# Performance work log

Hardware: AMD Instinct MI355X
Metric: run time of the kernel (lower is better)

The kernel has to match this reference:

```python
import math
import jax, jax.numpy as jnp
from jax import lax
import numpy as np

D_MODEL = 1024
BATCH = 8
SEQ = 8192
DEPTH = 4
DEC_BATCH = 4
DEC_SEQ = 4096

D_GROUP = 512
N_MIXERS = 3
D_MIX = N_MIXERS * D_GROUP
D_FF = 2816
EPS = 1e-6
CONV_W = 4
CONV_LEFT = CONV_W // 2
CONV_RIGHT = CONV_W - 1 - CONV_LEFT
LRU_BLOCKS = 8
LRU_BLOCK = D_GROUP // LRU_BLOCKS
LRU_C = 8.0
SSD_HEADS = 8
SSD_HEAD_DIM = D_GROUP // SSD_HEADS
SSD_STATE = 64
SSD_GROUPS = 2
SSD_HPG = SSD_HEADS // SSD_GROUPS
SSD_CHUNK = 128
SSD_XBC = D_GROUP + 2 * SSD_GROUPS * SSD_STATE
RET_HEADS = 4
RET_HEAD_DIM = D_GROUP // RET_HEADS
RET_CHUNK = 128
ROPE_BASE = 10000.0
PROJ_SIZES = (D_GROUP, D_GROUP, D_GROUP, SSD_XBC, 2 * SSD_HEADS, D_GROUP, D_GROUP, D_GROUP, D_GROUP)
D_PROJ = 7 * D_GROUP + SSD_XBC + 2 * SSD_HEADS


def _rmsnorm(x, w):
    xf = x.astype(jnp.float32)
    xf = xf * lax.rsqrt(jnp.mean(xf * xf, axis=-1, keepdims=True) + EPS)
    return (xf * w.astype(jnp.float32)).astype(x.dtype)


def _swiglu(x, w_gu, w_down):
    g, u = jnp.split(x @ w_gu, 2, axis=-1)
    return (jax.nn.silu(g) * u) @ w_down


def _centred_dwconv(x, w, b):
    s = x.shape[1]
    xp = jnp.pad(x, ((0, 0), (CONV_LEFT, CONV_RIGHT), (0, 0)))
    out = b
    for tap in range(CONV_W):
        out = out + xp[:, tap:tap + s] * w[tap]
    return out


def _linear_scan(a, b, reverse):
    def combine(e1, e2):
        a1, b1 = e1
        a2, b2 = e2
        return a1 * a2, a2 * b1 + b2
    return lax.associative_scan(combine, (a, b), reverse=reverse, axis=1)[1]


def _rglru_group(xb, gate, conv_w, conv_b, w_a, b_a, w_i, b_i, lam):
    f32 = jnp.float32
    bsz, s, _ = xb.shape
    xc = _centred_dwconv(xb, conv_w, conv_b).astype(f32)
    xblk = xc.reshape(bsz, s, LRU_BLOCKS, LRU_BLOCK)
    h_sum = jnp.zeros_like(xc)
    for d, rev in ((0, False), (1, True)):
        r = jax.nn.sigmoid(jnp.einsum('bsni,nij->bsnj', xblk, w_a[d].astype(f32)).reshape(bsz, s, D_GROUP) + b_a[d].astype(f32))
        i = jax.nn.sigmoid(jnp.einsum('bsni,nij->bsnj', xblk, w_i[d].astype(f32)).reshape(bsz, s, D_GROUP) + b_i[d].astype(f32))
        log_a = -LRU_C * r * jax.nn.softplus(-lam[d].astype(f32))
        u = jnp.sqrt(-jnp.expm1(2.0 * log_a)) * (i * xc)
        h_sum = h_sum + _linear_scan(jnp.exp(log_a), u, rev)
    return h_sum * jax.nn.gelu(gate.astype(f32))


def _ssd_chunked(x, dt, a, bm, cm):
    bsz, s, h, p = x.shape
    L = SSD_CHUNK
    nc = s // L
    x = x.reshape(bsz, nc, L, SSD_GROUPS, SSD_HPG, p)
    dt = dt.reshape(bsz, nc, L, SSD_GROUPS, SSD_HPG)
    bm = bm.reshape(bsz, nc, L, SSD_GROUPS, SSD_STATE)
    cm = cm.reshape(bsz, nc, L, SSD_GROUPS, SSD_STATE)
    acum = jnp.cumsum(dt * a.reshape(SSD_GROUPS, SSD_HPG), axis=2)
    acum_t = jnp.moveaxis(acum, 2, -1)
    dt_t = jnp.moveaxis(dt, 2, -1)
    tril = jnp.tril(jnp.ones((L, L), dtype=bool))
    seg = acum_t[..., :, None] - acum_t[..., None, :]
    decay = jnp.exp(jnp.where(tril, seg, -jnp.inf))
    cb = jnp.einsum('bcign,bcjgn->bcgij', cm, bm)
    w = cb[:, :, :, None] * decay * dt_t[..., None, :]
    y_diag = jnp.einsum('bcgkij,bcjgkp->bcigkp', w, x)
    decay_states = jnp.exp(acum_t[..., -1:] - acum_t) * dt_t
    states = jnp.einsum('bcgkl,bclgn,bclgkp->bcgkpn', decay_states, bm, x)
    chunk_decay = jnp.exp(acum_t[..., -1])

    def step(carry, inp):
        st, ad = inp
        return carry * ad[..., None, None] + st, carry

    init = jnp.zeros((bsz, SSD_GROUPS, SSD_HPG, p, SSD_STATE), x.dtype)
    _, prev = lax.scan(step, init, (jnp.moveaxis(states, 1, 0), jnp.moveaxis(chunk_decay, 1, 0)))
    prev = jnp.moveaxis(prev, 0, 1)
    y_off = jnp.einsum('bclgn,bcgkpn,bcgkl->bclgkp', cm, prev, jnp.exp(acum_t))
    return (y_diag + y_off).reshape(bsz, s, h, p)


def _ssd_group(z, xbc, dt_raw, conv_w, conv_b, dt_bias, a_log, d_skip, norm_w):
    f32 = jnp.float32
    bsz, s, _ = xbc.shape
    nbc = SSD_GROUPS * SSD_STATE
    xbc = jax.nn.silu(_centred_dwconv(xbc, conv_w, conv_b).astype(f32))
    xs = xbc[..., :D_GROUP].reshape(bsz, s, SSD_HEADS, SSD_HEAD_DIM)
    bm = xbc[..., D_GROUP:D_GROUP + nbc].reshape(bsz, s, SSD_GROUPS, SSD_STATE)
    cm = xbc[..., D_GROUP + nbc:].reshape(bsz, s, SSD_GROUPS, SSD_STATE)
    dt = jax.nn.softplus(dt_raw.astype(f32).reshape(bsz, s, 2, SSD_HEADS) + dt_bias.astype(f32))
    a = -jnp.exp(a_log.astype(f32))
    flip = lambda t: jnp.flip(t, axis=1)
    y_f = _ssd_chunked(xs, dt[:, :, 0], a[0], bm, cm)
    y_b = flip(_ssd_chunked(flip(xs), flip(dt[:, :, 1]), a[1], flip(bm), flip(cm)))
    y = (y_f + y_b + d_skip.astype(f32)[:, None] * xs).reshape(bsz, s, D_GROUP)
    y = y * jax.nn.silu(z.astype(f32))
    y = y * lax.rsqrt(jnp.mean(y * y, axis=-1, keepdims=True) + EPS)
    return y * norm_w.astype(f32)


def _rope(t):
    s, d = t.shape[1], t.shape[-1]
    inv_freq = 1.0 / (ROPE_BASE ** (jnp.arange(0, d, 2, dtype=jnp.float32) / d))
    ang = jnp.arange(s, dtype=jnp.float32)[:, None] * inv_freq[None, :]
    cos = jnp.cos(ang)[None, :, None, :]
    sin = jnp.sin(ang)[None, :, None, :]
    t1, t2 = jnp.split(t, 2, axis=-1)
    return jnp.concatenate([t1 * cos - t2 * sin, t1 * sin + t2 * cos], axis=-1)


def _retention_group(q, k, v, g, norm_w):
    f32 = jnp.float32
    bsz, s, _ = q.shape
    L = RET_CHUNK
    nc = s // L
    shp = (bsz, s, RET_HEADS, RET_HEAD_DIM)
    cshp = (bsz, nc, L, RET_HEADS, RET_HEAD_DIM)
    q = _rope(q.astype(f32).reshape(shp)).reshape(cshp)
    k = (_rope(k.astype(f32).reshape(shp)) * RET_HEAD_DIM ** -0.5).reshape(cshp)
    v = v.astype(f32).reshape(cshp)
    log_gamma = jnp.log1p(-jnp.exp2(-5.0 - jnp.arange(RET_HEADS, dtype=f32)))
    pos = jnp.arange(L, dtype=f32)
    d_intra = jnp.exp(log_gamma[:, None, None] * jnp.abs(pos[:, None] - pos[None, :]))
    scores = jnp.einsum('bcihd,bcjhd->bchij', q, k) * d_intra
    y = jnp.einsum('bchij,bcjhe->bcihe', scores, v)
    kv_f = jnp.einsum('bclhd,bclhe,hl->bchde', k, v, jnp.exp(log_gamma[:, None] * (L - 1.0 - pos)[None]))
    kv_b = jnp.einsum('bclhd,bclhe,hl->bchde', k, v, jnp.exp(log_gamma[:, None] * pos[None]))
    cdec = jnp.exp(log_gamma * L)[:, None, None]

    def step(carry, kv):
        return carry * cdec + kv, carry

    init = jnp.zeros((bsz, RET_HEADS, RET_HEAD_DIM, RET_HEAD_DIM), f32)
    _, r_f = lax.scan(step, init, jnp.moveaxis(kv_f, 1, 0))
    _, r_b = lax.scan(step, init, jnp.moveaxis(kv_b, 1, 0), reverse=True)
    r_f = jnp.moveaxis(r_f, 0, 1)
    r_b = jnp.moveaxis(r_b, 0, 1)
    y = y + jnp.einsum('bclhd,bchde,hl->bclhe', q, r_f, jnp.exp(log_gamma[:, None] * (pos + 1.0)[None]))
    y = y + jnp.einsum('bclhd,bchde,hl->bclhe', q, r_b, jnp.exp(log_gamma[:, None] * (L - pos)[None]))
    y = y.reshape(shp)
    mu = jnp.mean(y, axis=-1, keepdims=True)
    var = jnp.mean(jnp.square(y - mu), axis=-1, keepdims=True)
    y = ((y - mu) * lax.rsqrt(var + EPS)).reshape(bsz, s, D_GROUP) * norm_w.astype(f32)
    return y * jax.nn.silu(g.astype(f32))


def _mixer(xn, l, p):
    offsets = [int(o) for o in np.cumsum(PROJ_SIZES)[:-1]]
    (lru_x, lru_gate, ssd_z, ssd_xbc, ssd_dt, ret_q, ret_k, ret_v, ret_g) = jnp.split(xn @ p['w_in'][l], offsets, axis=-1)
    y_lru = _rglru_group(lru_x, lru_gate, p['lru_conv_w'][l], p['lru_conv_b'][l], p['lru_w_a'][l], p['lru_b_a'][l], p['lru_w_i'][l], p['lru_b_i'][l], p['lru_lam'][l])
    y_ssd = _ssd_group(ssd_z, ssd_xbc, ssd_dt, p['ssd_conv_w'][l], p['ssd_conv_b'][l], p['ssd_dt_bias'][l], p['ssd_a_log'][l], p['ssd_d'][l], p['ssd_norm'][l])
    y_ret = _retention_group(ret_q, ret_k, ret_v, ret_g, p['ret_norm'][l])
    y = jnp.concatenate([y_lru, y_ssd, y_ret], axis=-1).astype(xn.dtype)
    return y @ p['w_out'][l]


def _trunk(x, p):
    for l in range(DEPTH):
        x = x + 0.5 * _swiglu(_rmsnorm(x, p['ffn1_norm'][l]), p['ffn1_w_gu'][l], p['ffn1_w_down'][l])
        x = x + _mixer(_rmsnorm(x, p['mix_norm'][l]), l, p)
        x = x + 0.5 * _swiglu(_rmsnorm(x, p['ffn2_norm'][l]), p['ffn2_w_gu'][l], p['ffn2_w_down'][l])
    return _rmsnorm(x, p['final_norm'])


def setup_inputs(seed: int = 0) -> dict:
    key = jax.random.key(seed)
    ks = jax.random.split(key, 26)
    f32 = jnp.float32

    def nrm(k, shape, scale):
        return jax.random.normal(k, shape, f32) * scale

    def gain(k, shape):
        return 1.0 + 0.02 * jax.random.normal(k, shape, f32)

    u = jax.random.uniform(ks[13], (DEPTH, 2, D_GROUP), f32, 0.9, 0.999)
    a0 = u ** (1.0 / LRU_C)
    dt0 = jnp.exp(jax.random.uniform(ks[16], (DEPTH, 2, SSD_HEADS), f32, math.log(1e-3), math.log(1e-1)))
    return {
        'x_prompt': jax.random.normal(ks[0], (BATCH, SEQ, D_MODEL), f32),
        'x_sample': jax.random.normal(ks[1], (DEC_BATCH, DEC_SEQ, D_MODEL), f32),
        'ffn1_norm': gain(ks[2], (DEPTH, D_MODEL)),
        'ffn1_w_gu': nrm(ks[3], (DEPTH, D_MODEL, 2 * D_FF), D_MODEL ** -0.5),
        'ffn1_w_down': nrm(ks[4], (DEPTH, D_FF, D_MODEL), D_FF ** -0.5),
        'mix_norm': gain(ks[5], (DEPTH, D_MODEL)),
        'w_in': nrm(ks[6], (DEPTH, D_MODEL, D_PROJ), D_MODEL ** -0.5),
        'lru_conv_w': nrm(ks[7], (DEPTH, CONV_W, D_GROUP), CONV_W ** -0.5),
        'lru_conv_b': nrm(ks[8], (DEPTH, D_GROUP), 0.02),
        'lru_w_a': nrm(ks[9], (DEPTH, 2, LRU_BLOCKS, LRU_BLOCK, LRU_BLOCK), LRU_BLOCK ** -0.5),
        'lru_b_a': nrm(ks[10], (DEPTH, 2, D_GROUP), 0.02),
        'lru_w_i': nrm(ks[11], (DEPTH, 2, LRU_BLOCKS, LRU_BLOCK, LRU_BLOCK), LRU_BLOCK ** -0.5),
        'lru_b_i': nrm(ks[12], (DEPTH, 2, D_GROUP), 0.02),
        'lru_lam': jnp.log(a0) - jnp.log1p(-a0),
        'ssd_conv_w': nrm(ks[14], (DEPTH, CONV_W, SSD_XBC), CONV_W ** -0.5),
        'ssd_conv_b': nrm(ks[15], (DEPTH, SSD_XBC), 0.02),
        'ssd_dt_bias': dt0 + jnp.log(-jnp.expm1(-dt0)),
        'ssd_a_log': jnp.log(jax.random.uniform(ks[17], (DEPTH, 2, SSD_HEADS), f32, 1.0, 16.0)),
        'ssd_d': gain(ks[18], (DEPTH, SSD_HEADS)),
# ... rest of the reference not shown
```

## Files before the change

### kernel.hip

```cpp
#include <hip/hip_runtime.h>
#include <hip/hip_cooperative_groups.h>
#include <cstdio>
#include <cstdint>
namespace cg = cooperative_groups;
namespace pg8 {
#define PG8_LAS __attribute__((address_space(3)))
typedef unsigned short bf16_t;
typedef short bf16x8 __attribute__((ext_vector_type(8)));
typedef float f32x4 __attribute__((ext_vector_type(4)));
typedef unsigned u32x4 __attribute__((ext_vector_type(4)));
constexpr int BM = 256, BK = 64, HALF = 128, HTB = HALF * BK * 2  , STAGE_BYTES = 8 * HTB, NXCD = 8, WGM = 8;

__host__ __device__ __forceinline__ int lds_byte(int r, int c) { const int st = (r >> 4) * 2 + (c >> 5), rr = r & 15, cc = c & 31, ob = rr * 64 + cc * 2; return st * 1024 + (ob ^ (((ob >> 9) & 1) << 5)); }
__host__ __device__ __forceinline__ void stage_rc(int b, int& R, int& C) { const int st = b / 1024, sb = b % 1024, swz = sb ^ (((sb >> 9) & 1) << 5); R = (st >> 1) * 16 + swz / 64; C = (st & 1) * 32 + (swz % 64) / 2; }
__host__ __device__ __forceinline__ int perm32(int rho) { const int n = rho >> 4, i = rho & 15; return 8 * (i >> 2) + 4 * n + (i & 3); }

struct Unit { int pm, pn; };
struct Gemm { const bf16_t* A; const bf16_t* Bt; int M, N, K; };

struct StaticOrder {
    int nM, nN, nwg, G, c;
    __host__ __device__ void init(int M, int N, int G_, int c_) { nM = M / BM; nN = N / BM; nwg = nM * nN; G = G_; c = c_; }
    __host__ __device__ bool next(int i, Unit& u) const {
        const long L = (long)i * G + c; if (L >= nwg) return false;
// ... 188 lines not shown
    return v;
}
__device__ __forceinline__ float row_rs(const float* ssq, size_t row) {
    const f32x4 a = *(const f32x4*)(ssq + row * 16), b = *(const f32x4*)(ssq + row * 16 + 4), c = *(const f32x4*)(ssq + row * 16 + 8), d = *(const f32x4*)(ssq + row * 16 + 12);
    const float s = ((a[0] + a[1]) + (a[2] + a[3])) + ((b[0] + b[1]) + (b[2] + b[3])) + ((c[0] + c[1]) + (c[2] + c[3])) + ((d[0] + d[1]) + (d[2] + d[3]));
    return rsqrtf(s * (1.0f / DM) + EPSN);
}
__device__ __forceinline__ int launder_tid() { int t = threadIdx.x; asm volatile("" : "+v"(t)); return t; }
#define MFMA16(a, b, c) __builtin_amdgcn_mfma_f32_16x16x32_bf16((a), (b), (c), 0, 0, 0)
__device__ __forceinline__ bf16x8 ldfrag(const LAS bf16* p) { return *(const LAS bf16x8*)p; }

struct EpiGU {
    static constexpr bool PERM = true, AFTER_DRAIN = false;
    bf16* H; const float* ssq;
    __device__ __forceinline__ void operator()(const pg8::f32x4 (&acc)[2][2][4][2], const pg8::Unit& u, int wr, int wc, int fr, int fq) const {
        const int row0 = u.pm * 256 + wr * 64 + fr, col0 = u.pn * 128 + wc * 32 + 8 * fq;
#pragma unroll
        for (int ai = 0; ai < 2; ++ai)
#pragma unroll
            for (int m = 0; m < 4; ++m) {
                const size_t row = (size_t)(row0 + ai * 128 + m * 16);
                const float rs = row_rs(ssq, row);
                const pg8::f32x4 g0 = acc[ai][0][m][0] * rs, g1 = acc[ai][0][m][1] * rs, u0 = acc[ai][1][m][0] * rs, u1 = acc[ai][1][m][1] * rs;
                u32x4 w;
                w.x = pk2(siluf(g0[0]) * u0[0], siluf(g0[1]) * u0[1]); w.y = pk2(siluf(g0[2]) * u0[2], siluf(g0[3]) * u0[3]);
                w.z = pk2(siluf(g1[0]) * u1[0], siluf(g1[1]) * u1[1]); w.w = pk2(siluf(g1[2]) * u1[2], siluf(g1[3]) * u1[3]);
                *(u32x4*)(H + row * DFF + col0) = w;
                asm volatile("" ::: "memory");
            }
    }
};
struct EpiProj {
    static constexpr bool PERM = true, AFTER_DRAIN = false;
    bf16* P; const float* ssq; int row_off;
    __device__ __forceinline__ void operator()(const pg8::f32x4 (&acc)[2][2][4][2], const pg8::Unit& u, int wr, int wc, int fr, int fq) const {
        const int row0 = u.pm * 256 + wr * 64 + fr, col0 = u.pn * 256 + wc * 32 + 8 * fq;
#pragma unroll
        for (int ai = 0; ai < 2; ++ai)
#pragma unroll
            for (int m = 0; m < 4; ++m) {
                const size_t row = (size_t)(row0 + ai * 128 + m * 16);
                const float rs = row_rs(ssq, row + row_off);
#pragma unroll
                for (int bj = 0; bj < 2; ++bj) {
                    const pg8::f32x4 v0 = acc[ai][bj][m][0] * rs, v1 = acc[ai][bj][m][1] * rs;
                    u32x4 w; w.x = pk2(v0[0], v0[1]); w.y = pk2(v0[2], v0[3]); w.z = pk2(v1[0], v1[1]); w.w = pk2(v1[2], v1[3]);
                    *(u32x4*)(P + row * PLD + col0 + bj * 128) = w;
                }
                asm volatile("" ::: "memory");
            }
    }
};
struct EpiRes {
    static constexpr bool PERM = true, AFTER_DRAIN = false;
    float* X; bf16* XB; float* ssq; float coef; int row_off;
    __device__ __forceinline__ void operator()(const pg8::f32x4 (&acc)[2][2][4][2], const pg8::Unit& u, int wr, int wc, int fr, int fq) const {
        const int row0 = row_off + u.pm * 256 + wr * 64 + fr, col0 = u.pn * 256 + wc * 32 + 8 * fq;
#pragma unroll
        for (int ai = 0; ai < 2; ++ai)
#pragma unroll
            for (int m = 0; m < 4; ++m) {
                const size_t row = (size_t)(row0 + ai * 128 + m * 16);
                float s = 0.f;
#pragma unroll
                for (int bj = 0; bj < 2; ++bj) {
                    float* xp = X + row * DM + col0 + bj * 128;
                    pg8::f32x4 x0 = *(const pg8::f32x4*)xp, x1 = *(const pg8::f32x4*)(xp + 4);
                    x0 += acc[ai][bj][m][0] * coef; x1 += acc[ai][bj][m][1] * coef;
                    *(pg8::f32x4*)xp = x0; *(pg8::f32x4*)(xp + 4) = x1;
                    s += (x0[0] * x0[0] + x0[1] * x0[1]) + (x0[2] * x0[2] + x0[3] * x0[3]) + (x1[0] * x1[0] + x1[1] * x1[1]) + (x1[2] * x1[2] + x1[3] * x1[3]);
                    u32x4 w; w.x = pk2(x0[0], x0[1]); w.y = pk2(x0[2], x0[3]); w.z = pk2(x1[0], x1[1]); w.w = pk2(x1[2], x1[3]);
                    *(u32x4*)(XB + row * DM + col0 + bj * 128) = w;
                }
                s += __shfl_xor(s, 16); s += __shfl_xor(s, 32);
                if (fq == 0) ssq[row * 16 + u.pn * 4 + wc] = s;
                asm volatile("" ::: "memory");
            }
    }
};

__device__ __forceinline__ int colmap(int kind, int n) {
    if (kind == 0) return n;
    if (kind == 1) { const int t = n >> 8, w = n & 255; return w < 128 ? 128 * t + w : DFF + 128 * t + (w - 128); }
    return n < 2304 ? n : (n < 4352 ? n + 16 : (n < 4368 ? n - 4352 + 2304 : -1));
}
__device__ __forceinline__ void transpose_item(const float* W, int K, int Nsrc, int Ndst, const float* kscale, bf16* WT, int kind, int item, int lane, LAS float* scr) {
    const int nblk = Ndst / 32, kb = item / nblk, nb = item % nblk, k0 = 64 * kb, n0 = 32 * nb;
    const int sc = colmap(kind, n0 + (lane & 31));
#pragma unroll 8
    for (int i = 0; i < 32; ++i) { const int kk = 2 * i + (lane >> 5); float v = 0.f; if (sc >= 0) { v = W[(size_t)(k0 + kk) * Nsrc + sc]; if (kscale) v *= kscale[k0 + kk]; } scr[kk * 33 + (lane & 31)] = v; }
    asm volatile("s_waitcnt lgkmcnt(0)" ::: "memory");
    const int c = lane & 7;
#pragma unroll
    for (int j = 0; j < 4; ++j) { const int n = (lane >> 3) + 8 * j; const LAS float* s = scr + (8 * c) * 33 + n;
        u32x4 o; o.x = pk2(s[0 * 33], s[1 * 33]); o.y = pk2(s[2 * 33], s[3 * 33]); o.z = pk2(s[4 * 33], s[5 * 33]); o.w = pk2(s[6 * 33], s[7 * 33]);
        *(u32x4*)(WT + (size_t)(n0 + n) * K + k0 + 8 * c) = o; }
    asm volatile("s_waitcnt lgkmcnt(0)" ::: "memory");
}

struct Args { const float* in[26]; float* out; unsigned char* ws; };

__device__ __forceinline__ f32x8 conv8(const bf16* proj, int lrow, int pcol, int pos, int seqlen, const float* cw, int cw_ld, const float* cb, int ccol) {
    f32x8 acc = ld8f(cb + ccol);
#pragma unroll
    for (int k = 0; k < 4; ++k) {
        const int s = pos + k - 2;
        if (s >= 0 && s < seqlen) {
            const u32x4 raw = *(const u32x4*)(proj + (size_t)(lrow + k - 2) * PLD + pcol);
            acc += ld8f(cw + k * cw_ld + ccol) * unpack8(raw);
        }
    }
    return acc;
}

__device__ __forceinline__ void ret_item(LAS unsigned char* lds, const bf16* proj, bf16* yout, const float* rcos, const float* rsin, int gv, int vloc, int hd, int dir) {
    const int tid = launder_tid(), wid = __builtin_amdgcn_readfirstlane(tid >> 6), lane = tid & 63, fr = lane & 15, fq = lane >> 4;
    constexpr int LD = 136;
    LAS bf16* KN = (LAS bf16*)lds; LAS bf16* KTW = KN + 128 * LD; LAS bf16* VT = KTW + 128 * LD; LAS bf16* RT = VT + 128 * LD;
    const int seqlen = gv < 8 ? 8192 : 4096;
    const float l2g = log2f(1.0f - exp2f(-5.0f - (float)hd));
    const float cdec = exp2f(l2g * 128.0f);
    const float kscale = 0.08838834764831845f;
    f32x4 R[8];
#pragma unroll
    for (int i = 0; i < 8; ++i) R[i] = (f32x4){0.f, 0.f, 0.f, 0.f};
    for (int i = tid; i < 128 * LD / 2; i += 512) ((LAS unsigned*)RT)[i] = 0u;
    __syncthreads();
    for (int c = 0; c < 64; ++c) {
        const int cc = dir ? 63 - c : c;
        const int lrow0 = vloc * 8192 + cc * 128, pos0 = (cc * 128) % seqlen;
        bool next_reset = false;
        if (c < 63) { const int ncc = dir ? cc - 1 : cc + 1; const int np = (ncc * 128) % seqlen; next_reset = dir ? (np + 128 == seqlen) : (np == 0); }
        {
            const int r = tid >> 2, c4 = tid & 3, d1 = 16 * c4;
            const bf16* kb = proj + (size_t)(lrow0 + r) * PLD + PC_K + 128 * hd;
            const float wl = exp2f(l2g * (float)(dir ? r : 127 - r));
            const int pos = pos0 + r;
#pragma unroll
            for (int hf = 0; hf < 2; ++hf) {
                const f32x8 t1 = unpack8(*(const u32x4*)(kb + d1 + 8 * hf)), t2 = unpack8(*(const u32x4*)(kb + 64 + d1 + 8 * hf));
                const f32x8 cs = ld8f(rcos + (size_t)pos * 64 + d1 + 8 * hf), sn = ld8f(rsin + (size_t)pos * 64 + d1 + 8 * hf);
                const f32x8 o1 = (t1 * cs - t2 * sn) * kscale, o2 = (t1 * sn + t2 * cs) * kscale;
                if (dir == 0) { *(LAS u32x4*)(KN + r * LD + d1 + 8 * hf) = pack8(o1); *(LAS u32x4*)(KN + r * LD + 64 + d1 + 8 * hf) = pack8(o2); }
#pragma unroll
                for (int e = 0; e < 8; ++e) { KTW[(d1 + 8 * hf + e) * LD + r] = f2bf(o1[e] * wl); KTW[(64 + d1 + 8 * hf + e) * LD + r] = f2bf(o2[e] * wl); }
            }
            const bf16* vb = proj + (size_t)(lrow0 + r) * PLD + PC_V + 128 * hd + 32 * c4;
#pragma unroll
            for (int q4 = 0; q4 < 4; ++q4) {
                const u32x4 w = *(const u32x4*)(vb + 8 * q4);
                LAS bf16* vt = VT + (32 * c4 + 8 * q4) * LD + r;
                vt[0 * LD] = (bf16)(w.x & 0xffffu); vt[1 * LD] = (bf16)(w.x >> 16); vt[2 * LD] = (bf16)(w.y & 0xffffu); vt[3 * LD] = (bf16)(w.y >> 16);
                vt[4 * LD] = (bf16)(w.z & 0xffffu); vt[5 * LD] = (bf16)(w.z >> 16); vt[6 * LD] = (bf16)(w.w & 0xffffu); vt[7 * LD] = (bf16)(w.w >> 16);
            }
        }
        const int qi = 16 * wid + fr;
        bf16x8 qf[4];
        {
            const bf16* qb = proj + (size_t)(lrow0 + qi) * PLD + PC_Q + 128 * hd + 8 * fq;
            const int pos = pos0 + qi;
#pragma unroll
            for (int ks = 0; ks < 2; ++ks) {
                const f32x8 t1 = unpack8(*(const u32x4*)(qb + 32 * ks)), t2 = unpack8(*(const u32x4*)(qb + 64 + 32 * ks));
                const f32x8 cs = ld8f(rcos + (size_t)pos * 64 + 32 * ks + 8 * fq), sn = ld8f(rsin + (size_t)pos * 64 + 32 * ks + 8 * fq);
                qf[ks] = __builtin_bit_cast(bf16x8, pack8(t1 * cs - t2 * sn)); qf[ks + 2] = __builtin_bit_cast(bf16x8, pack8(t1 * sn + t2 * cs));
            }
        }
        __syncthreads();
        unsigned sp[8][2];
        if (dir == 0) {
#pragma unroll
            for (int ct = 0; ct < 8; ++ct) {
                f32x4 a = (f32x4){0.f, 0.f, 0.f, 0.f};
#pragma unroll
                for (int ks = 0; ks < 4; ++ks) a = MFMA16(ldfrag(KN + (16 * ct + fr) * LD + 32 * ks + 8 * fq), qf[ks], a);
                const int j0 = 16 * ct + 4 * fq;
                float dv[4];
#pragma unroll
                for (int e = 0; e < 4; ++e) { const int dd = qi - (j0 + e); dv[e] = a[e] * exp2f(l2g * (float)(dd < 0 ? -dd : dd)); }
                sp[ct][0] = pk2(dv[0], dv[1]); sp[ct][1] = pk2(dv[2], dv[3]);
            }
            __syncthreads();
#pragma unroll
            for (int ct = 0; ct < 8; ++ct) { u32x2 w; w.x = sp[ct][0]; w.y = sp[ct][1]; *(LAS u32x2*)(KN + qi * LD + 16 * ct + 4 * fq) = w; }
        }
        {
            const float rsc = exp2f(l2g * (float)(dir ? 128 - qi : qi + 1));
            f32x4 Y[8];
#pragma unroll
            for (int ct = 0; ct < 8; ++ct) {
                f32x4 a = (f32x4){0.f, 0.f, 0.f, 0.f};
#pragma unroll
                for (int ks = 0; ks < 4; ++ks) a = MFMA16(ldfrag(RT + (16 * ct + fr) * LD + 32 * ks + 8 * fq), qf[ks], a);
                Y[ct] = a * rsc;
            }
            if (dir == 0) {
#pragma unroll
                for (int ks = 0; ks < 4; ++ks) {
                    const bf16x8 pf = ldfrag(KN + qi * LD + 32 * ks + 8 * fq);
#pragma unroll
                    for (int ct = 0; ct < 8; ++ct) Y[ct] = MFMA16(ldfrag(VT + (16 * ct + fr) * LD + 32 * ks + 8 * fq), pf, Y[ct]);
                }
            }
            bf16* yo = yout + (size_t)(lrow0 + qi) * YLD + 1024 + 128 * hd + 4 * fq;
#pragma unroll
            for (int ct = 0; ct < 8; ++ct) { u32x2 w; w.x = pk2(Y[ct][0], Y[ct][1]); w.y = pk2(Y[ct][2], Y[ct][3]); *(u32x2*)(yo + 16 * ct) = w; }
        }
#pragma unroll
        for (int ct = 0; ct < 8; ++ct) R[ct] *= cdec;
#pragma unroll
        for (int ks = 0; ks < 4; ++ks) {
            const bf16x8 kf = ldfrag(KTW + (16 * wid + fr) * LD + 32 * ks + 8 * fq);
#pragma unroll
            for (int ct = 0; ct < 8; ++ct) R[ct] = MFMA16(kf, ldfrag(VT + (16 * ct + fr) * LD + 32 * ks + 8 * fq), R[ct]);
        }
        if (next_reset) {
#pragma unroll
            for (int ct = 0; ct < 8; ++ct) R[ct] = (f32x4){0.f, 0.f, 0.f, 0.f};
        }
        __syncthreads();
#pragma unroll
        for (int ct = 0; ct < 8; ++ct) { u32x2 w; w.x = pk2(R[ct][0], R[ct][1]); w.y = pk2(R[ct][2], R[ct][3]); *(LAS u32x2*)(RT + (16 * ct + fr) * LD + 16 * wid + 4 * fq) = w; }
    }
    __syncthreads();
}

__device__ __forceinline__ void ssd_item(LAS unsigned char* lds, const bf16* proj, bf16* yout, const float* cw, const float* cb, const float* dt_bias, const float* a_log, const float* dskip,
                                         int gv, int vloc, int hh, int dir) {
    const int tid = launder_tid(), wid = __builtin_amdgcn_readfirstlane(tid >> 6), lane = tid & 63, fr = lane & 15, fq = lane >> 4;
    constexpr int LDL = 136, LDS_ = 72;
    LAS bf16* XST = (LAS bf16*)lds;
    LAS bf16* CN = XST + 64 * LDL;
    LAS bf16* BN = CN + 128 * LDS_;
    LAS bf16* BTW = BN + 128 * LDS_;
    LAS bf16* PP = BTW + 64 * LDL;
    LAS bf16* HL = PP + 128 * LDL;
    LAS float* DT = (LAS float*)(HL + 64 * LDS_);
    LAS float* ACUM = DT + 128;
    LAS float* CWL = ACUM + 128;
    const int seqlen = gv < 8 ? 8192 : 4096, grp = hh >> 2;
    const float aneg = -__expf(a_log[dir * 8 + hh]), dtb = dt_bias[dir * 8 + hh], dsk = dskip[hh];
    const int cg8 = tid % 24, rb = tid / 24, sec = cg8 >> 3, c8 = (cg8 & 7) * 8, i0 = 8 * rb;
    const int xc = sec == 0 ? 64 * hh + c8 : (sec == 1 ? 512 + 64 * grp + c8 : 640 + 64 * grp + c8);
    const bool stager = tid < 384;
    f32x4 Hc[2];
    Hc[0] = (f32x4){0.f, 0.f, 0.f, 0.f}; Hc[1] = (f32x4){0.f, 0.f, 0.f, 0.f};
    for (int i = tid; i < 64 * LDS_ / 2; i += 512) ((LAS unsigned*)HL)[i] = 0u;
    for (int i = tid; i < 5 * 192; i += 512) { const int k = i / 192, cc2 = i % 192, s2 = cc2 >> 6, o = cc2 & 63; const int col = s2 == 0 ? 64 * hh + o : (s2 == 1 ? 512 + 64 * grp + o : 640 + 64 * grp + o);
        CWL[i] = k < 4 ? cw[k * 768 + col] : cb[col]; }
    u32x4 raw[11]; float dtraw = 0.f;
#define SSD_LOAD(CC) do { const int lr0_ = vloc * 8192 + (CC) * 128, p0_ = ((CC) * 128) % seqlen; \
        if (stager) { _Pragma("unroll") for (int r = 0; r < 11; ++r) { const int s_ = p0_ + i0 - 2 + r; raw[r] = (u32x4){0u, 0u, 0u, 0u}; \
            if (s_ >= 0 && s_ < seqlen) raw[r] = *(const u32x4*)(proj + (size_t)(lr0_ + i0 - 2 + r) * PLD + PC_XBC + xc); } } \
        if (tid < 128) dtraw = bf2f(proj[(size_t)(lr0_ + tid) * PLD + PC_DT + dir * 8 + hh]); } while (0)
    SSD_LOAD(dir ? 63 : 0);
    __syncthreads();
// ... 186 lines not shown
                    const float a = __expf(la);
                    av[e] = a;
                    uv[e] = sqrtf(fmaxf((1.0f - a) * (1.0f + a), 0.f)) * ig * xv[e];
                }
                *(LAS f32x4*)(AA + t * 64 + c0) = av; *(LAS f32x4*)(UU + t * 64 + c0) = uv;
            }
        }
        __syncthreads();
        {
            const int ch = tid & 63, seg = tid >> 6;
            float Pp = 1.f, h = 0.f;
#pragma unroll
            for (int k = 0; k < 16; ++k) { const int o = seg * 16 + k, tt = dir ? 127 - o : o; const float a = AA[tt * 64 + ch], u = UU[tt * 64 + ch]; h = a * h + u; Pp *= a; }
            AGG[(seg * 64 + ch) * 2] = Pp; AGG[(seg * 64 + ch) * 2 + 1] = h;
            __syncthreads();
            float cin = CARRY[(c & 1) * 64 + ch];
            for (int s = 0; s < seg; ++s) cin = AGG[(s * 64 + ch) * 2] * cin + AGG[(s * 64 + ch) * 2 + 1];
            h = cin;
            bf16* yo = yout + (size_t)lrow0 * YLD + 64 * nb + ch;
#pragma unroll
            for (int k = 0; k < 16; ++k) { const int o = seg * 16 + k, tt = dir ? 127 - o : o; const float a = AA[tt * 64 + ch], u = UU[tt * 64 + ch]; h = a * h + u; yo[(size_t)tt * YLD] = f2bf(h); }
            if (seg == 7) CARRY[((c + 1) & 1) * 64 + ch] = next_reset ? 0.f : h;
        }
    }
#undef LRU_LOAD
    __syncthreads();
}

__global__ void __launch_bounds__(512, 2) mega_fwd(Args args) {
    extern __shared__ __attribute__((aligned(16))) unsigned char lds_raw[];
    LAS unsigned char* lds = (LAS unsigned char*)lds_raw;
    cg::grid_group grid = cg::this_grid();
    const int tid = threadIdx.x, lane = tid & 63, wid = __builtin_amdgcn_readfirstlane(tid >> 6), G = gridDim.x, bx = blockIdx.x;
    unsigned char* ws = args.ws;
    float* X = args.out;
    bf16* XB = (bf16*)(ws + WS_XB); float* SSQ = (float*)(ws + WS_SSQ);
    float* RCOS = (float*)(ws + WS_ROPE); float* RSIN = RCOS + 8192 * 64;
    bf16* PROJ = (bf16*)(ws + WS_PROJ); bf16* YF = (bf16*)(ws + WS_Y); bf16* YBK = (bf16*)(ws + WS_YB); bf16* HB = (bf16*)(ws + WS_H);
    const int gw = bx * 8 + wid, NGW = G * 8;

    {
        LAS float* scr = (LAS float*)(lds + wid * 16384);
        constexpr int I_GU = (DM / 64) * (NGU / 32), I_D = (DFF / 64) * (DM / 32), I_IN = (DM / 64) * (NIN / 32), I_OUT = (NMIX / 64) * (DM / 32);
        constexpr int I_LAYER = 2 * I_GU + 2 * I_D + I_IN + I_OUT;
        for (int it = gw; it < NLAYER * I_LAYER; it += NGW) {
            const int l = it / I_LAYER; int r = it % I_LAYER;
            if (r < I_GU) { transpose_item(args.in[3] + (size_t)l * DM * NGU, DM, NGU, NGU, args.in[2] + l * DM, (bf16*)(ws + WS_WGU1 + l * SZ_WGU), 1, r, lane, scr); continue; } r -= I_GU;
            if (r < I_GU) { transpose_item(args.in[23] + (size_t)l * DM * NGU, DM, NGU, NGU, args.in[22] + l * DM, (bf16*)(ws + WS_WGU2 + l * SZ_WGU), 1, r, lane, scr); continue; } r -= I_GU;
            if (r < I_D) { transpose_item(args.in[4] + (size_t)l * DFF * DM, DFF, DM, DM, nullptr, (bf16*)(ws + WS_WD1 + l * SZ_WD), 0, r, lane, scr); continue; } r -= I_D;
            if (r < I_D) { transpose_item(args.in[24] + (size_t)l * DFF * DM, DFF, DM, DM, nullptr, (bf16*)(ws + WS_WD2 + l * SZ_WD), 0, r, lane, scr); continue; } r -= I_D;
            if (r < I_IN) { transpose_item(args.in[6] + (size_t)l * DM * W_IN_SRC, DM, W_IN_SRC, NIN, args.in[5] + l * DM, (bf16*)(ws + WS_WIN + l * SZ_WIN), 2, r, lane, scr); continue; } r -= I_IN;
            transpose_item(args.in[21] + (size_t)l * NMIX * DM, NMIX, DM, DM, nullptr, (bf16*)(ws + WS_WOUT + l * SZ_WOUT), 0, r, lane, scr);
        }
        for (int m = gw; m < TT; m += NGW) {
            const float* src = m < 65536 ? args.in[0] + (size_t)m * DM : args.in[1] + (size_t)(m - 65536) * DM;
            float s = 0.f;
#pragma unroll
            for (int j = 0; j < 4; ++j) {
                const f32x4 v = *(const f32x4*)(src + 256 * j + 4 * lane);
                *(f32x4*)(X + (size_t)m * DM + 256 * j + 4 * lane) = v;
                u32x2 w; w.x = pk2(v[0], v[1]); w.y = pk2(v[2], v[3]);
                *(u32x2*)(XB + (size_t)m * DM + 256 * j + 4 * lane) = w;
                s += (v[0] * v[0] + v[1] * v[1]) + (v[2] * v[2] + v[3] * v[3]);
            }
            s = wave_sum(s);
            if (lane < 16) SSQ[(size_t)m * 16 + lane] = lane == 0 ? s : 0.f;
        }
        for (int i = bx * 512 + tid; i < 8192 * 64; i += G * 512) {
            const int pos = i >> 6, f = i & 63;
            const float inv = 1.0f / powf(10000.0f, (float)(2 * f) / 128.0f);
            const float ang = (float)pos * inv;
            RCOS[i] = cosf(ang); RSIN[i] = sinf(ang);
        }
    }
    grid.sync();

    for (int l = 0; l < NLAYER; ++l) {
        for (int st = 0; st < 3; ++st) {
            const int nsub = st == 1 ? 2 : 1;
            for (int sub = 0; sub < nsub; ++sub) {
                if (st != 1) {
                    const bf16* Wgu = (const bf16*)(ws + (st == 0 ? WS_WGU1 : WS_WGU2) + l * SZ_WGU);
                    pg8::Gemm g{XB, Wgu, TT, NGU, DM}; pg8::StaticOrder S; S.init(TT, NGU, G, bx);
                    EpiGU E{HB, SSQ};
#ifndef NO_GU
                    pg8::gemm_phase<EpiGU, pg8::StaticOrder, PG8_ALIGN, PG8_SP2>(lds, g, S, E);
#endif
                } else {
                    const bf16* Win = (const bf16*)(ws + WS_WIN + l * SZ_WIN);
                    pg8::Gemm g{XB + (size_t)sub * THALF * DM, Win, THALF, NIN, DM}; pg8::StaticOrder S; S.init(THALF, NIN, G, bx);
                    EpiProj E{PROJ, SSQ, sub * THALF};
#ifndef NO_PROJ
                    pg8::gemm_phase<EpiProj, pg8::StaticOrder, PG8_ALIGN, PG8_SP2>(lds, g, S, E);
#endif
                }
                grid.sync();
                if (st == 1) {
                    for (int item = bx; item < 200; item += G) {
                        if (item < 40) {
                            const int vloc = item >> 3, hd = (item & 7) >> 1, dir = item & 1;
#ifndef NO_RET
                            ret_item(lds, PROJ, dir ? YBK : YF, RCOS, RSIN, sub * 5 + vloc, vloc, hd, dir);
#endif
                        } else if (item < 120) {
                            const int q = item - 40, vloc = q >> 4, hh = (q & 15) >> 1, dir = q & 1;
#ifndef NO_SSD
                            ssd_item(lds, PROJ, dir ? YBK : YF, args.in[14] + (size_t)l * 4 * 768, args.in[15] + l * 768, args.in[16] + l * 16, args.in[17] + l * 16, args.in[18] + l * 8,
                                     sub * 5 + vloc, vloc, hh, dir);
#endif
                        } else {
                            const int q = item - 120, vloc = q >> 4, nb = (q & 15) >> 1, dir = q & 1;
#ifndef NO_LRU
                            lru_item(lds, PROJ, dir ? YBK : YF, args.in[7] + (size_t)l * 4 * 512, args.in[8] + l * 512, args.in[9] + (size_t)l * 2 * 8 * 64 * 64, args.in[10] + l * 1024,
                                     args.in[11] + (size_t)l * 2 * 8 * 64 * 64, args.in[12] + l * 1024, args.in[13] + l * 1024, sub * 5 + vloc, vloc, nb, dir);
#endif
                        }
                    }
                    grid.sync();
                    {
                        const float* ssd_norm = args.in[19] + l * 512; const float* ret_norm = args.in[20] + l * 512;
                        const f32x8 nw_s = ld8f(ssd_norm + 8 * lane), nw_r = ld8f(ret_norm + 8 * lane);
                        for (int row = gw; row < THALF; row += NGW) {
                            bf16* yr = YF + (size_t)row * YLD; const bf16* yb = YBK + (size_t)row * YLD; const bf16* pr = PROJ + (size_t)row * PLD;
                            {
                                const f32x8 a = unpack8(*(const u32x4*)(yr + 8 * lane)), b = unpack8(*(const u32x4*)(yb + 8 * lane)), gt = unpack8(*(const u32x4*)(pr + PC_GATE + 8 * lane));
                                f32x8 o;
#pragma unroll
                                for (int e = 0; e < 8; ++e) o[e] = (a[e] + b[e]) * gelu_tanh(gt[e]);
                                *(u32x4*)(yr + 8 * lane) = pack8(o);
                            }
                            {
                                const f32x8 a = unpack8(*(const u32x4*)(yr + 512 + 8 * lane)), b = unpack8(*(const u32x4*)(yb + 512 + 8 * lane)), z = unpack8(*(const u32x4*)(pr + PC_Z + 8 * lane));
                                f32x8 v; float ss = 0.f;
#pragma unroll
                                for (int e = 0; e < 8; ++e) { v[e] = (a[e] + b[e]) * siluf(z[e]); ss += v[e] * v[e]; }
                                ss = wave_sum(ss);
                                const float rs = rsqrtf(ss * (1.0f / 512.0f) + EPSN);
                                *(u32x4*)(yr + 512 + 8 * lane) = pack8(v * rs * nw_s);
                            }
                            {
                                const f32x8 a = unpack8(*(const u32x4*)(yr + 1024 + 8 * lane)), b = unpack8(*(const u32x4*)(yb + 1024 + 8 * lane)), gg = unpack8(*(const u32x4*)(pr + PC_G + 8 * lane));
                                f32x8 v = a + b; float s1 = 0.f;
#pragma unroll
                                for (int e = 0; e < 8; ++e) s1 += v[e];
                                s1 += __shfl_xor(s1, 1); s1 += __shfl_xor(s1, 2); s1 += __shfl_xor(s1, 4); s1 += __shfl_xor(s1, 8);
                                const float mu = s1 * (1.0f / 128.0f); float s2 = 0.f;
#pragma unroll
                                for (int e = 0; e < 8; ++e) { v[e] -= mu; s2 += v[e] * v[e]; }
                                s2 += __shfl_xor(s2, 1); s2 += __shfl_xor(s2, 2); s2 += __shfl_xor(s2, 4); s2 += __shfl_xor(s2, 8);
                                const float rs = rsqrtf(s2 * (1.0f / 128.0f) + EPSN);
                                f32x8 o;
#pragma unroll
                                for (int e = 0; e < 8; ++e) o[e] = v[e] * rs * nw_r[e] * siluf(gg[e]);
                                *(u32x4*)(yr + 1024 + 8 * lane) = pack8(o);
                            }
                        }
                    }
                    grid.sync();
                }
                {
                    pg8::Gemm g; float coef; int roff;
                    if (st != 1) { g = pg8::Gemm{HB, (const bf16*)(ws + (st == 0 ? WS_WD1 : WS_WD2) + l * SZ_WD), TT, DM, DFF}; coef = 0.5f; roff = 0; }
                    else { g = pg8::Gemm{YF, (const bf16*)(ws + WS_WOUT + l * SZ_WOUT), THALF, DM, NMIX}; coef = 1.0f; roff = sub * THALF; }
                    pg8::StaticOrder S; S.init(g.M, g.N, G, bx);
                    EpiRes E{X, XB, SSQ, coef, roff};
#ifndef NO_RES
                    pg8::gemm_phase<EpiRes, pg8::StaticOrder, PG8_ALIGN, PG8_SP2>(lds, g, S, E);
#endif
                }
                grid.sync();
            }
        }
    }
    {
        const float* fw = args.in[25];
        for (int m = gw; m < TT; m += NGW) {
            const float rs = row_rs(SSQ, (size_t)m);
#pragma unroll
            for (int j = 0; j < 4; ++j) {
                float* p = X + (size_t)m * DM + 256 * j + 4 * lane;
                const f32x4 v = *(const f32x4*)p, w = *(const f32x4*)(fw + 256 * j + 4 * lane);
                *(f32x4*)p = v * rs * w;
            }
        }
    }
}

extern "C" void kernel_launch(void* const* d_in, const int* in_sizes, int n_in, void* d_out, int out_size, void* d_ws, size_t ws_size, hipStream_t stream) {
    static int grid = 0;
    if (grid == 0) {
        if (n_in != 26 || out_size != TT * DM || ws_size < WS_NEED) { fprintf(stderr, "kernel_launch: unexpected problem (n_in %d, out %d, ws %zu, need %zu)\n", n_in, out_size, ws_size, (size_t)WS_NEED); grid = -1; return; }
        int dev = 0, cus = 0, per_cu = 0;
        if (hipGetDevice(&dev) != hipSuccess || hipDeviceGetAttribute(&cus, hipDeviceAttributeMultiprocessorCount, dev) != hipSuccess) { grid = -1; return; }
        if (hipFuncSetAttribute((const void*)mega_fwd, hipFuncAttributeMaxDynamicSharedMemorySize, LDS_BYTES) != hipSuccess) { fprintf(stderr, "kernel_launch: hipFuncSetAttribute failed\n"); grid = -1; return; }
        if (hipOccupancyMaxActiveBlocksPerMultiprocessor(&per_cu, (const void*)mega_fwd, 512, LDS_BYTES) != hipSuccess || per_cu < 1) { fprintf(stderr, "kernel_launch: occupancy query says %d\n", per_cu); per_cu = 1; }
        (void)hipGetLastError();
        grid = cus;
    }
    if (grid < 0) return;
    Args a{};
    for (int i = 0; i < 26; ++i) a.in[i] = (const float*)d_in[i];
    a.out = (float*)d_out; a.ws = (unsigned char*)d_ws;
    void* kargs[] = {&a};
    hipError_t e = hipLaunchCooperativeKernel((const void*)mega_fwd, dim3(grid), dim3(512), kargs, LDS_BYTES, stream);
    if (e != hipSuccess) fprintf(stderr, "kernel_launch: cooperative launch failed: %s (grid %d)\n", hipGetErrorString(e), grid);
}
```

Baseline: 24.24 ms.

## Fuse RoPE and key scaling into projection epilogue; prefetch retention chunk loads

Moves the rotary embedding and key scaling for the retention Q/K columns into the input-projection GEMM epilogue. The W_in column order is permuted so each 256-wide tile holds matching rotation halves. The retention kernel now reads pre-rotated Q/K straight into registers, prefetches the next chunk's K/V/Q during compute, and hoists the decay weights out of the chunk loop. Kernel args are read through the kernarg segment pointer to relieve register pressure. The cost is extra cos/sin loads and branching in the projection epilogue, and more live registers in the retention item.

New measurement: 22.60 ms. 1.07x faster.

```diff
diff --git a/kernel.hip b/kernel.hip
--- a/kernel.hip
+++ b/kernel.hip
@@ -244,9 +244,33 @@
 };
 struct EpiProj {
     static constexpr bool PERM = true, AFTER_DRAIN = false;
-    bf16* P; const float* ssq; int row_off;
+    bf16* P; const float* ssq; int row_off; const float* rcos; const float* rsin;
     __device__ __forceinline__ void operator()(const pg8::f32x4 (&acc)[2][2][4][2], const pg8::Unit& u, int wr, int wc, int fr, int fq) const {
         const int row0 = u.pm * 256 + wr * 64 + fr, col0 = u.pn * 256 + wc * 32 + 8 * fq;
+        if (u.pn >= 9 && u.pn <= 12) {
+            const float ksc = u.pn >= 11 ? 0.08838834764831845f : 1.0f;
+            const int d0 = 32 * (wc & 1) + 8 * fq, colr = u.pn * 256 + 128 * (wc >> 1) + d0;
+#pragma unroll
+            for (int ai = 0; ai < 2; ++ai)
+#pragma unroll
+                for (int m = 0; m < 4; ++m) {
+                    const size_t row = (size_t)(row0 + ai * 128 + m * 16);
+                    const int gr = (int)row + row_off, pos = gr < 65536 ? (gr & 8191) : (gr & 4095);
+                    const float rs = row_rs(ssq, (size_t)gr) * ksc;
+                    u32x4 w1, w2;
+#pragma unroll
+                    for (int n = 0; n < 2; ++n) {
+                        const pg8::f32x4 cs = *(const pg8::f32x4*)(rcos + (size_t)pos * 64 + d0 + 4 * n), sn = *(const pg8::f32x4*)(rsin + (size_t)pos * 64 + d0 + 4 * n);
+                        const pg8::f32x4 t1 = acc[ai][0][m][n] * rs, t2 = acc[ai][1][m][n] * rs;
+                        const pg8::f32x4 o1 = t1 * cs - t2 * sn, o2 = t1 * sn + t2 * cs;
+                        if (n == 0) { w1.x = pk2(o1[0], o1[1]); w1.y = pk2(o1[2], o1[3]); w2.x = pk2(o2[0], o2[1]); w2.y = pk2(o2[2], o2[3]); }
+                        else { w1.z = pk2(o1[0], o1[1]); w1.w = pk2(o1[2], o1[3]); w2.z = pk2(o2[0], o2[1]); w2.w = pk2(o2[2], o2[3]); }
+                    }
+                    *(u32x4*)(P + row * PLD + colr) = w1; *(u32x4*)(P + row * PLD + colr + 64) = w2;
+                    asm volatile("" ::: "memory");
+                }
+            return;
+        }
 #pragma unroll
         for (int ai = 0; ai < 2; ++ai)
 #pragma unroll
@@ -294,7 +318,9 @@
 __device__ __forceinline__ int colmap(int kind, int n) {
     if (kind == 0) return n;
     if (kind == 1) { const int t = n >> 8, w = n & 255; return w < 128 ? 128 * t + w : DFF + 128 * t + (w - 128); }
-    return n < 2304 ? n : (n < 4352 ? n + 16 : (n < 4368 ? n - 4352 + 2304 : -1));
+    if (n < 2304) return n;
+    if (n < 3328) { const int t = n >> 8, w = n & 255, bj = w >> 7, o = w & 127; return 256 * t + 128 * (o >> 6) + (o & 63) + 64 * bj + 16; }
+    return n < 4352 ? n + 16 : (n < 4368 ? n - 4352 + 2304 : -1);
 }
 __device__ __forceinline__ void transpose_item(const float* W, int K, int Nsrc, int Ndst, const float* kscale, bf16* WT, int kind, int item, int lane, LAS float* scr) {
     const int nblk = Ndst / 32, kb = item / nblk, nb = item % nblk, k0 = 64 * kb, n0 = 32 * nb;
@@ -311,6 +337,8 @@
 }
 
 struct Args { const float* in[26]; float* out; unsigned char* ws; };
+typedef const __attribute__((address_space(4))) Args* KArgsPtr;
+__device__ __forceinline__ KArgsPtr kargs() { KArgsPtr p = (KArgsPtr)__builtin_amdgcn_kernarg_segment_ptr(); asm volatile("" : "+s"(p)); return p; }
 
 __device__ __forceinline__ f32x8 conv8(const bf16* proj, int lrow, int pcol, int pos, int seqlen, const float* cw, int cw_ld, const float* cb, int ccol) {
     f32x8 acc = ld8f(cb + ccol);
@@ -325,59 +353,55 @@
     return acc;
 }
 
-__device__ __forceinline__ void ret_item(LAS unsigned char* lds, const bf16* proj, bf16* yout, const float* rcos, const float* rsin, int gv, int vloc, int hd, int dir) {
+__device__ __forceinline__ void ret_item(LAS unsigned char* lds, const bf16* proj, bf16* yout, int gv, int vloc, int hd, int dir) {
     const int tid = launder_tid(), wid = __builtin_amdgcn_readfirstlane(tid >> 6), lane = tid & 63, fr = lane & 15, fq = lane >> 4;
     constexpr int LD = 136;
     LAS bf16* KN = (LAS bf16*)lds; LAS bf16* KTW = KN + 128 * LD; LAS bf16* VT = KTW + 128 * LD; LAS bf16* RT = VT + 128 * LD;
     const int seqlen = gv < 8 ? 8192 : 4096;
     const float l2g = log2f(1.0f - exp2f(-5.0f - (float)hd));
     const float cdec = exp2f(l2g * 128.0f);
-    const float kscale = 0.08838834764831845f;
+    const int i0 = 4 * (tid >> 4), c8 = 8 * (tid & 15), qi = 16 * wid + fr;
+    float wl[4];
+#pragma unroll
+    for (int r = 0; r < 4; ++r) wl[r] = exp2f(l2g * (float)(dir ? i0 + r : 127 - (i0 + r)));
+    const float rsc = exp2f(l2g * (float)(dir ? 128 - qi : qi + 1));
     f32x4 R[8];
 #pragma unroll
     for (int i = 0; i < 8; ++i) R[i] = (f32x4){0.f, 0.f, 0.f, 0.f};
     for (int i = tid; i < 128 * LD / 2; i += 512) ((LAS unsigned*)RT)[i] = 0u;
+    u32x4 kraw[4], vraw[4], qraw[4];
+#define RET_LOAD(CC) do { const int lr0_ = vloc * 8192 + (CC) * 128; \
+        _Pragma("unroll") for (int r = 0; r < 4; ++r) { const bf16* rp_ = proj + (size_t)(lr0_ + i0 + r) * PLD + 128 * hd + c8; kraw[r] = *(const u32x4*)(rp_ + PC_K); vraw[r] = *(const u32x4*)(rp_ + PC_V); } \
+        _Pragma("unroll") for (int ks = 0; ks < 4; ++ks) qraw[ks] = *(const u32x4*)(proj + (size_t)(lr0_ + qi) * PLD + PC_Q + 128 * hd + 32 * ks + 8 * fq); } while (0)
+    RET_LOAD(dir ? 63 : 0);
     __syncthreads();
     for (int c = 0; c < 64; ++c) {
         const int cc = dir ? 63 - c : c;
-        const int lrow0 = vloc * 8192 + cc * 128, pos0 = (cc * 128) % seqlen;
+        const int lrow0 = vloc * 8192 + cc * 128;
         bool next_reset = false;
         if (c < 63) { const int ncc = dir ? cc - 1 : cc + 1; const int np = (ncc * 128) % seqlen; next_reset = dir ? (np + 128 == seqlen) : (np == 0); }
         {
-            const int r = tid >> 2, c4 = tid & 3, d1 = 16 * c4;
-            const bf16* kb = proj + (size_t)(lrow0 + r) * PLD + PC_K + 128 * hd;
-            const float wl = exp2f(l2g * (float)(dir ? r : 127 - r));
-            const int pos = pos0 + r;
-#pragma unroll
-            for (int hf = 0; hf < 2; ++hf) {
-                const f32x8 t1 = unpack8(*(const u32x4*)(kb + d1 + 8 * hf)), t2 = unpack8(*(const u32x4*)(kb + 64 + d1 + 8 * hf));
-                const f32x8 cs = ld8f(rcos + (size_t)pos * 64 + d1 + 8 * hf), sn = ld8f(rsin + (size_t)pos * 64 + d1 + 8 * hf);
-                const f32x8 o1 = (t1 * cs - t2 * sn) * kscale, o2 = (t1 * sn + t2 * cs) * kscale;
-                if (dir == 0) { *(LAS u32x4*)(KN + r * LD + d1 + 8 * hf) = pack8(o1); *(LAS u32x4*)(KN + r * LD + 64 + d1 + 8 * hf) = pack8(o2); }
-#pragma unroll
-                for (int e = 0; e < 8; ++e) { KTW[(d1 + 8 * hf + e) * LD + r] = f2bf(o1[e] * wl); KTW[(64 + d1 + 8 * hf + e) * LD + r] = f2bf(o2[e] * wl); }
-            }
-            const bf16* vb = proj + (size_t)(lrow0 + r) * PLD + PC_V + 128 * hd + 32 * c4;
-#pragma unroll
-            for (int q4 = 0; q4 < 4; ++q4) {
-                const u32x4 w = *(const u32x4*)(vb + 8 * q4);
-                LAS bf16* vt = VT + (32 * c4 + 8 * q4) * LD + r;
-                vt[0 * LD] = (bf16)(w.x & 0xffffu); vt[1 * LD] = (bf16)(w.x >> 16); vt[2 * LD] = (bf16)(w.y & 0xffffu); vt[3 * LD] = (bf16)(w.y >> 16);
-                vt[4 * LD] = (bf16)(w.z & 0xffffu); vt[5 * LD] = (bf16)(w.z >> 16); vt[6 * LD] = (bf16)(w.w & 0xffffu); vt[7 * LD] = (bf16)(w.w >> 16);
-            }
-        }
-        const int qi = 16 * wid + fr;
+            if (dir == 0) {
+#pragma unroll
+                for (int r = 0; r < 4; ++r) *(LAS u32x4*)(KN + (i0 + r) * LD + c8) = kraw[r];
+            }
+            LAS bf16* kt = KTW + c8 * LD + i0; LAS bf16* vt = VT + c8 * LD + i0;
+#pragma unroll
+            for (int m = 0; m < 4; ++m) {
+                u32x2 we, wo;
+                we.x = pk2(bflo(kraw[0][m]) * wl[0], bflo(kraw[1][m]) * wl[1]); we.y = pk2(bflo(kraw[2][m]) * wl[2], bflo(kraw[3][m]) * wl[3]);
+                wo.x = pk2(bfhi(kraw[0][m]) * wl[0], bfhi(kraw[1][m]) * wl[1]); wo.y = pk2(bfhi(kraw[2][m]) * wl[2], bfhi(kraw[3][m]) * wl[3]);
+                *(LAS u32x2*)(kt + (2 * m) * LD) = we; *(LAS u32x2*)(kt + (2 * m + 1) * LD) = wo;
+                u32x2 ve, vo;
+                ve.x = (vraw[0][m] & 0xffffu) | (vraw[1][m] << 16); ve.y = (vraw[2][m] & 0xffffu) | (vraw[3][m] << 16);
+                vo.x = (vraw[0][m] >> 16) | (vraw[1][m] & 0xffff0000u); vo.y = (vraw[2][m] >> 16) | (vraw[3][m] & 0xffff0000u);
+                *(LAS u32x2*)(vt + (2 * m) * LD) = ve; *(LAS u32x2*)(vt + (2 * m + 1) * LD) = vo;
+            }
+        }
         bf16x8 qf[4];
-        {
-            const bf16* qb = proj + (size_t)(lrow0 + qi) * PLD + PC_Q + 128 * hd + 8 * fq;
-            const int pos = pos0 + qi;
-#pragma unroll
-            for (int ks = 0; ks < 2; ++ks) {
-                const f32x8 t1 = unpack8(*(const u32x4*)(qb + 32 * ks)), t2 = unpack8(*(const u32x4*)(qb + 64 + 32 * ks));
-                const f32x8 cs = ld8f(rcos + (size_t)pos * 64 + 32 * ks + 8 * fq), sn = ld8f(rsin + (size_t)pos * 64 + 32 * ks + 8 * fq);
-                qf[ks] = __builtin_bit_cast(bf16x8, pack8(t1 * cs - t2 * sn)); qf[ks + 2] = __builtin_bit_cast(bf16x8, pack8(t1 * sn + t2 * cs));
-            }
-        }
+#pragma unroll
+        for (int ks = 0; ks < 4; ++ks) qf[ks] = __builtin_bit_cast(bf16x8, qraw[ks]);
+        if (c < 63) { const int ncc = dir ? cc - 1 : cc + 1; RET_LOAD(ncc); }
         __syncthreads();
         unsigned sp[8][2];
         if (dir == 0) {
@@ -397,7 +421,6 @@
             for (int ct = 0; ct < 8; ++ct) { u32x2 w; w.x = sp[ct][0]; w.y = sp[ct][1]; *(LAS u32x2*)(KN + qi * LD + 16 * ct + 4 * fq) = w; }
         }
         {
-            const float rsc = exp2f(l2g * (float)(dir ? 128 - qi : qi + 1));
             f32x4 Y[8];
 #pragma unroll
             for (int ct = 0; ct < 8; ++ct) {
@@ -434,6 +457,7 @@
 #pragma unroll
         for (int ct = 0; ct < 8; ++ct) { u32x2 w; w.x = pk2(R[ct][0], R[ct][1]); w.y = pk2(R[ct][2], R[ct][3]); *(LAS u32x2*)(RT + (16 * ct + fr) * LD + 16 * wid + 4 * fq) = w; }
     }
+#undef RET_LOAD
     __syncthreads();
 }
 
@@ -686,28 +710,29 @@
     LAS unsigned char* lds = (LAS unsigned char*)lds_raw;
     cg::grid_group grid = cg::this_grid();
     const int tid = threadIdx.x, lane = tid & 63, wid = __builtin_amdgcn_readfirstlane(tid >> 6), G = gridDim.x, bx = blockIdx.x;
-    unsigned char* ws = args.ws;
-    float* X = args.out;
+    unsigned char* ws; float* X;
+    { KArgsPtr KA0 = kargs(); ws = KA0->ws; X = KA0->out; }
     bf16* XB = (bf16*)(ws + WS_XB); float* SSQ = (float*)(ws + WS_SSQ);
     float* RCOS = (float*)(ws + WS_ROPE); float* RSIN = RCOS + 8192 * 64;
     bf16* PROJ = (bf16*)(ws + WS_PROJ); bf16* YF = (bf16*)(ws + WS_Y); bf16* YBK = (bf16*)(ws + WS_YB); bf16* HB = (bf16*)(ws + WS_H);
     const int gw = bx * 8 + wid, NGW = G * 8;
 
     {
+        KArgsPtr KA = kargs();
         LAS float* scr = (LAS float*)(lds + wid * 16384);
         constexpr int I_GU = (DM / 64) * (NGU / 32), I_D = (DFF / 64) * (DM / 32), I_IN = (DM / 64) * (NIN / 32), I_OUT = (NMIX / 64) * (DM / 32);
         constexpr int I_LAYER = 2 * I_GU + 2 * I_D + I_IN + I_OUT;
         for (int it = gw; it < NLAYER * I_LAYER; it += NGW) {
             const int l = it / I_LAYER; int r = it % I_LAYER;
-            if (r < I_GU) { transpose_item(args.in[3] + (size_t)l * DM * NGU, DM, NGU, NGU, args.in[2] + l * DM, (bf16*)(ws + WS_WGU1 + l * SZ_WGU), 1, r, lane, scr); continue; } r -= I_GU;
-            if (r < I_GU) { transpose_item(args.in[23] + (size_t)l * DM * NGU, DM, NGU, NGU, args.in[22] + l * DM, (bf16*)(ws + WS_WGU2 + l * SZ_WGU), 1, r, lane, scr); continue; } r -= I_GU;
-            if (r < I_D) { transpose_item(args.in[4] + (size_t)l * DFF * DM, DFF, DM, DM, nullptr, (bf16*)(ws + WS_WD1 + l * SZ_WD), 0, r, lane, scr); continue; } r -= I_D;
-            if (r < I_D) { transpose_item(args.in[24] + (size_t)l * DFF * DM, DFF, DM, DM, nullptr, (bf16*)(ws + WS_WD2 + l * SZ_WD), 0, r, lane, scr); continue; } r -= I_D;
-            if (r < I_IN) { transpose_item(args.in[6] + (size_t)l * DM * W_IN_SRC, DM, W_IN_SRC, NIN, args.in[5] + l * DM, (bf16*)(ws + WS_WIN + l * SZ_WIN), 2, r, lane, scr); continue; } r -= I_IN;
-            transpose_item(args.in[21] + (size_t)l * NMIX * DM, NMIX, DM, DM, nullptr, (bf16*)(ws + WS_WOUT + l * SZ_WOUT), 0, r, lane, scr);
+            if (r < I_GU) { transpose_item(KA->in[3] + (size_t)l * DM * NGU, DM, NGU, NGU, KA->in[2] + l * DM, (bf16*)(ws + WS_WGU1 + l * SZ_WGU), 1, r, lane, scr); continue; } r -= I_GU;
+            if (r < I_GU) { transpose_item(KA->in[23] + (size_t)l * DM * NGU, DM, NGU, NGU, KA->in[22] + l * DM, (bf16*)(ws + WS_WGU2 + l * SZ_WGU), 1, r, lane, scr); continue; } r -= I_GU;
+            if (r < I_D) { transpose_item(KA->in[4] + (size_t)l * DFF * DM, DFF, DM, DM, nullptr, (bf16*)(ws + WS_WD1 + l * SZ_WD), 0, r, lane, scr); continue; } r -= I_D;
+            if (r < I_D) { transpose_item(KA->in[24] + (size_t)l * DFF * DM, DFF, DM, DM, nullptr, (bf16*)(ws + WS_WD2 + l * SZ_WD), 0, r, lane, scr); continue; } r -= I_D;
+            if (r < I_IN) { transpose_item(KA->in[6] + (size_t)l * DM * W_IN_SRC, DM, W_IN_SRC, NIN, KA->in[5] + l * DM, (bf16*)(ws + WS_WIN + l * SZ_WIN), 2, r, lane, scr); continue; } r -= I_IN;
+            transpose_item(KA->in[21] + (size_t)l * NMIX * DM, NMIX, DM, DM, nullptr, (bf16*)(ws + WS_WOUT + l * SZ_WOUT), 0, r, lane, scr);
         }
         for (int m = gw; m < TT; m += NGW) {
-            const float* src = m < 65536 ? args.in[0] + (size_t)m * DM : args.in[1] + (size_t)(m - 65536) * DM;
+            const float* src = m < 65536 ? KA->in[0] + (size_t)m * DM : KA->in[1] + (size_t)(m - 65536) * DM;
             float s = 0.f;
 #pragma unroll
             for (int j = 0; j < 4; ++j) {
@@ -743,7 +768,7 @@
                 } else {
                     const bf16* Win = (const bf16*)(ws + WS_WIN + l * SZ_WIN);
                     pg8::Gemm g{XB + (size_t)sub * THALF * DM, Win, THALF, NIN, DM}; pg8::StaticOrder S; S.init(THALF, NIN, G, bx);
-                    EpiProj E{PROJ, SSQ, sub * THALF};
+                    EpiProj E{PROJ, SSQ, sub * THALF, RCOS, RSIN};
 #ifndef NO_PROJ
                     pg8::gemm_phase<EpiProj, pg8::StaticOrder, PG8_ALIGN, PG8_SP2>(lds, g, S, E);
 #endif
@@ -751,28 +776,30 @@
                 grid.sync();
                 if (st == 1) {
                     for (int item = bx; item < 200; item += G) {
+                        KArgsPtr KA = kargs();
                         if (item < 40) {
                             const int vloc = item >> 3, hd = (item & 7) >> 1, dir = item & 1;
 #ifndef NO_RET
-                            ret_item(lds, PROJ, dir ? YBK : YF, RCOS, RSIN, sub * 5 + vloc, vloc, hd, dir);
+                            ret_item(lds, PROJ, dir ? YBK : YF, sub * 5 + vloc, vloc, hd, dir);
 #endif
                         } else if (item < 120) {
                             const int q = item - 40, vloc = q >> 4, hh = (q & 15) >> 1, dir = q & 1;
 #ifndef NO_SSD
-                            ssd_item(lds, PROJ, dir ? YBK : YF, args.in[14] + (size_t)l * 4 * 768, args.in[15] + l * 768, args.in[16] + l * 16, args.in[17] + l * 16, args.in[18] + l * 8,
+                            ssd_item(lds, PROJ, dir ? YBK : YF, KA->in[14] + (size_t)l * 4 * 768, KA->in[15] + l * 768, KA->in[16] + l * 16, KA->in[17] + l * 16, KA->in[18] + l * 8,
                                      sub * 5 + vloc, vloc, hh, dir);
 #endif
                         } else {
                             const int q = item - 120, vloc = q >> 4, nb = (q & 15) >> 1, dir = q & 1;
 #ifndef NO_LRU
-                            lru_item(lds, PROJ, dir ? YBK : YF, args.in[7] + (size_t)l * 4 * 512, args.in[8] + l * 512, args.in[9] + (size_t)l * 2 * 8 * 64 * 64, args.in[10] + l * 1024,
-                                     args.in[11] + (size_t)l * 2 * 8 * 64 * 64, args.in[12] + l * 1024, args.in[13] + l * 1024, sub * 5 + vloc, vloc, nb, dir);
+                            lru_item(lds, PROJ, dir ? YBK : YF, KA->in[7] + (size_t)l * 4 * 512, KA->in[8] + l * 512, KA->in[9] + (size_t)l * 2 * 8 * 64 * 64, KA->in[10] + l * 1024,
+                                     KA->in[11] + (size_t)l * 2 * 8 * 64 * 64, KA->in[12] + l * 1024, KA->in[13] + l * 1024, sub * 5 + vloc, vloc, nb, dir);
 #endif
                         }
                     }
                     grid.sync();
                     {
-                        const float* ssd_norm = args.in[19] + l * 512; const float* ret_norm = args.in[20] + l * 512;
+                        KArgsPtr KA = kargs();
+                        const float* ssd_norm = KA->in[19] + l * 512; const float* ret_norm = KA->in[20] + l * 512;
                         const f32x8 nw_s = ld8f(ssd_norm + 8 * lane), nw_r = ld8f(ret_norm + 8 * lane);
                         for (int row = gw; row < THALF; row += NGW) {
                             bf16* yr = YF + (size_t)row * YLD; const bf16* yb = YBK + (size_t)row * YLD; const bf16* pr = PROJ + (size_t)row * PLD;
@@ -827,7 +854,8 @@
         }
     }
     {
-        const float* fw = args.in[25];
+        KArgsPtr KA = kargs();
+        const float* fw = KA->in[25];
         for (int m = gw; m < TT; m += NGW) {
             const float rs = row_rs(SSQ, (size_t)m);
 #pragma unroll
```
